# Performance work log

Measured on AMD Instinct MI355X. Metric: run time of the kernel, lower is better.

The kernel has to match this reference:

```python
import math
import jax
import jax.numpy as jnp
from jax import lax
import numpy as np

D_MODEL = 1024
BATCH = 8
SEQ = 2048
DEPTH = 2
DEC_BATCH = 128
DEC_SEQ = 1
PAST_LEN = 16384

N_EVEN = (DEPTH + 1) // 2
N_ODD = DEPTH // 2
EXPAND = 2
W_MIX = EXPAND * D_MODEL
H_A = 8
DK_A = 128
DV_A = 128
CONV_W = 4
CONV_CH_A = H_A * (2 * DK_A + DV_A)
CHUNK_A = 64
H_B = 8
DK_B = 64
DV_B = 128
CHUNK_B = 64
H_C = 4
DK_C = 128
DV_C = 256
GLA_RANK = 16
GLA_TAU = 16.0
CHUNK_C = 16
H_D = 4
DK_D = 128
DV_D = 256
CHUNK_D = 64
ROPE_BASE = 10000.0
EPS = 1e-6

EVEN_SPLIT = [CONV_CH_A, H_A, H_A, H_B * DK_B, H_B * DK_B, H_B * DV_B, 2 * H_B, H_B * DV_B, W_MIX]
ODD_SPLIT = [H_C * DK_C, H_C * DK_C, H_C * DV_C, GLA_RANK, H_D * DK_D, H_D * DK_D, H_D * DV_D, W_MIX]
P_EVEN = sum(EVEN_SPLIT)
P_ODD = sum(ODD_SPLIT)


def _split(x, sizes):
    idx = [int(i) for i in np.cumsum(sizes)[:-1]]
    return jnp.split(x, idx, axis=-1)


def _rms(x, w):
    xf = x.astype(jnp.float32)
    y = xf * lax.rsqrt(jnp.mean(xf * xf, axis=-1, keepdims=True) + EPS)
    return (y * w.astype(jnp.float32)).astype(x.dtype)


def _l2n(x):
    return x * lax.rsqrt(jnp.sum(x * x, axis=-1, keepdims=True) + EPS)


def _to_chunks(x, L):
    B, T = x.shape[:2]
    return jnp.moveaxis(x.reshape((B, T // L, L) + x.shape[2:]), 1, 0)


def _from_chunks(y):
    y = jnp.moveaxis(y, 0, 1)
    return y.reshape((y.shape[0], y.shape[1] * y.shape[2]) + y.shape[3:])


def _causal_conv(u, buf, w):
    T = u.shape[1]
    full = jnp.concatenate([buf, u], axis=1)
    y = full[:, 0:T] * w[0]
    for j in range(1, CONV_W):
        y = y + full[:, j:j + T] * w[j]
    return y, full[:, T:]


def _rotary(x, pos):
    half = x.shape[-1] // 2
    inv = ROPE_BASE ** (-jnp.arange(half, dtype=jnp.float32) / half)
    ang = pos.astype(jnp.float32)[:, None] * inv[None, :]
    cos = jnp.cos(ang)[:, None, :]
    sin = jnp.sin(ang)[:, None, :]
    x1, x2 = x[..., :half], x[..., half:]
    return jnp.concatenate([x1 * cos - x2 * sin, x1 * sin + x2 * cos], axis=-1)


def _gated_delta(q, k, v, beta, g, S0):
    L = math.gcd(q.shape[1], CHUNK_A)
    tri_incl = jnp.tril(jnp.ones((L, L), bool))
    tri_strict = jnp.tril(jnp.ones((L, L), bool), -1)
    eye = jnp.eye(L, dtype=jnp.float32)

    def step(S, inp):
        qc, kc, vc, bc, gc = inp
        bh = jnp.moveaxis(jnp.cumsum(gc, axis=1), 1, 2)
        decay = jnp.exp(jnp.where(tri_incl, bh[..., :, None] - bh[..., None, :], -jnp.inf))
        beta_h = jnp.moveaxis(bc, 1, 2)
        kk = jnp.einsum('bthd,bshd->bhts', kc, kc)
        A = jnp.where(tri_strict, decay * kk, 0.0) * beta_h[..., :, None]
        gam = jnp.exp(bh)[..., None]
        rhs = beta_h[..., None] * (jnp.moveaxis(vc, 1, 2) - gam * jnp.einsum('bthd,bhde->bhte', kc, S))
        U = lax.linalg.triangular_solve(A + eye, rhs, left_side=True, lower=True, unit_diagonal=True)
        qk = jnp.einsum('bthd,bshd->bhts', qc, kc) * decay
        o = gam * jnp.einsum('bthd,bhde->bhte', qc, S) + jnp.einsum('bhts,bhse->bhte', qk, U)
        last = bh[..., -1:]
        S_new = jnp.exp(last)[..., None] * S + jnp.einsum('bshd,bhs,bhse->bhde', kc, jnp.exp(last - bh), U)
        return S_new, jnp.moveaxis(o, 1, 2)

    S, o = lax.scan(step, S0, tuple(_to_chunks(a, L) for a in (q, k, v, beta, g)))
    return _from_chunks(o), S


def _mlstm(q, k, v, ig, fg, C0, n0, m0):
    L = math.gcd(q.shape[1], CHUNK_B)
    tri = jnp.tril(jnp.ones((L, L), bool))

    def step(carry, inp):
        C, n, m = carry
        qc, kc, vc, ic, fc = inp
        b = jnp.moveaxis(jnp.cumsum(jax.nn.log_sigmoid(fc), axis=1), 1, 2)
        ih = jnp.moveaxis(ic, 1, 2)
        D = jnp.where(tri, b[..., :, None] - b[..., None, :] + ih[..., None, :], -jnp.inf)
        w0 = b + m[..., None]
        m_t = jnp.maximum(w0, jnp.max(D, axis=-1))
        P = jnp.exp(D - m_t[..., None]) * jnp.einsum('bthd,bshd->bhts', qc, kc)
        s0 = jnp.exp(w0 - m_t)
        num = s0[..., None] * jnp.einsum('bthd,bhde->bhte', qc, C) + jnp.einsum('bhts,bshe->bhte', P, vc)
        den = s0 * jnp.einsum('bthd,bhd->bht', qc, n) + jnp.sum(P, axis=-1)
        h = num / jnp.maximum(jnp.abs(den), jnp.exp(-m_t))[..., None]
        m_end = m_t[..., -1]
        we = jnp.exp(b[..., -1:] - b + ih - m_end[..., None])
        se = jnp.exp(b[..., -1] + m - m_end)
        C_new = se[..., None, None] * C + jnp.einsum('bshd,bhs,bshe->bhde', kc, we, vc)
        n_new = se[..., None] * n + jnp.einsum('bshd,bhs->bhd', kc, we)
        return (C_new, n_new, m_end), jnp.moveaxis(h, 1, 2)

    (C, n, m), h = lax.scan(step, (C0, n0, m0), tuple(_to_chunks(a, L) for a in (q, k, v, ig, fg)))
    return _from_chunks(h), C, n, m


def _gla(q, k, v, g, S0):
    L = math.gcd(q.shape[1], CHUNK_C)
    tri = jnp.tril(jnp.ones((L, L), bool))[None, :, :, None, None]

    def step(S, inp):
        qc, kc, vc, gc = inp
        b = jnp.cumsum(gc, axis=1)
        dec = jnp.exp(jnp.where(tri, b[:, :, None] - b[:, None, :], -jnp.inf))
        att = jnp.sum(qc[:, :, None] * kc[:, None] * dec, axis=-1)
        o = jnp.einsum('bthd,bhde->bthe', qc * jnp.exp(b), S) + jnp.einsum('btsh,bshe->bthe', att, vc)
        bl = b[:, -1]
        S_new = jnp.exp(bl)[..., None] * S + jnp.einsum('bshd,bshe->bhde', kc * jnp.exp(bl[:, None] - b), vc)
        return S_new, o

    S, o = lax.scan(step, S0, tuple(_to_chunks(a, L) for a in (q, k, v, g)))
    return _from_chunks(o), S


def _retention(q, k, v, S0):
    L = math.gcd(q.shape[1], CHUNK_D)
    lg = jnp.log(1.0 - 2.0 ** (-5.0 - jnp.arange(H_D, dtype=jnp.float32)))
    idx = jnp.arange(L, dtype=jnp.float32)
    rel = idx[:, None] - idx[None, :]
    Dm = jnp.where(rel >= 0, jnp.exp(lg[:, None, None] * jnp.maximum(rel, 0.0)), 0.0)
    inner = jnp.exp(lg[None, :] * (idx[:, None] + 1.0))
    end = jnp.exp(lg[None, :] * (L - 1.0 - idx[:, None]))
    gL = jnp.exp(lg * L)

    def step(S, inp):
        qc, kc, vc = inp
        att = jnp.einsum('bthd,bshd->bhts', qc, kc) * Dm
        o = jnp.einsum('bthd,bhde->bthe', qc, S) * inner[None, :, :, None] + jnp.einsum('bhts,bshe->bthe', att, vc)
        S_new = gL[:, None, None] * S + jnp.einsum('bshd,bshe->bhde', kc * end[None, :, :, None], vc)
        return S_new, o

    S, o = lax.scan(step, S0, tuple(_to_chunks(a, L) for a in (q, k, v)))
    return _from_chunks(o), S


def _even_mixer(h, s_gdn, s_conv, s_mc, s_mn, s_mm, w_in, w_out, conv_w, a_log, dt_bias,
                gdn_norm_w, gate_b, mlstm_norm_w):
    B, T, _ = h.shape
    f32 = jnp.float32
    proj = (h @ w_in).astype(f32)
    u_a, beta_pre, a_pre, q_b, k_b, v_b, if_pre, o_pre, z = _split(proj, EVEN_SPLIT)
    u_conv, new_conv = _causal_conv(u_a, s_conv.astype(f32), conv_w.astype(f32))
    q_a, k_a, v_a = _split(jax.nn.silu(u_conv), [H_A * DK_A, H_A * DK_A, H_A * DV_A])
    q_a = _l2n(q_a.reshape(B, T, H_A, DK_A)) * (DK_A ** -0.5)
    k_a = _l2n(k_a.reshape(B, T, H_A, DK_A))
    v_a = v_a.reshape(B, T, H_A, DV_A)
    beta = jax.nn.sigmoid(beta_pre)
    g_a = -jnp.exp(a_log.astype(f32)) * jax.nn.softplus(a_pre + dt_bias.astype(f32))
    o_a, new_gdn = _gated_delta(q_a, k_a, v_a, beta, g_a, s_gdn.astype(f32))
    o_a = _rms(o_a, gdn_norm_w).reshape(B, T, H_A * DV_A)
    if_pre = if_pre + gate_b.astype(f32)
    q_b = q_b.reshape(B, T, H_B, DK_B)
    k_b = k_b.reshape(B, T, H_B, DK_B) * (DK_B ** -0.5)
    v_b = v_b.reshape(B, T, H_B, DV_B)
    h_b, new_mc, new_mn, new_mm = _mlstm(q_b, k_b, v_b, if_pre[..., :H_B], if_pre[..., H_B:],
                                         s_mc.astype(f32), s_mn.astype(f32), s_mm.astype(f32))
    h_b = jax.nn.sigmoid(o_pre) * _rms(h_b, mlstm_norm_w).reshape(B, T, H_B * DV_B)
    y = jnp.concatenate([o_a, h_b], axis=-1) * jax.nn.silu(z)
    return y.astype(h.dtype) @ w_out, new_gdn, new_conv, new_mc, new_mn, new_mm


def _odd_mixer(h, pos, s_gla, s_ret, w_in, w_out, gla_w2, gla_b2, gla_norm_w, ret_norm_w):
    B, T, _ = h.shape
    f32 = jnp.float32
    proj = (h @ w_in).astype(f32)
    q_c, k_c, v_c, g_lr, q_d, k_d, v_d, z = _split(proj, ODD_SPLIT)
    g_c = jax.nn.log_sigmoid(g_lr @ gla_w2.astype(f32) + gla_b2.astype(f32)) / GLA_TAU
    o_c, new_gla = _gla(q_c.reshape(B, T, H_C, DK_C) * (DK_C ** -0.5), k_c.reshape(B, T, H_C, DK_C),
                        v_c.reshape(B, T, H_C, DV_C), g_c.reshape(B, T, H_C, DK_C), s_gla.astype(f32))
    o_c = _rms(o_c, gla_norm_w).reshape(B, T, H_C * DV_C)
    q_d = _rotary(q_d.reshape(B, T, H_D, DK_D), pos)
    k_d = _rotary(k_d.reshape(B, T, H_D, DK_D), pos) * (DK_D ** -0.5)
    o_d, new_ret = _retention(q_d, k_d, v_d.reshape(B, T, H_D, DV_D), s_ret.astype(f32))
    o_d = _rms(o_d, ret_norm_w).reshape(B, T, H_D * DV_D)
    y = jnp.concatenate([o_c, o_d], axis=-1) * jax.nn.silu(z)
    return y.astype(h.dtype) @ w_out, new_gla, new_ret


def _trunk(x, c, pos, st_gdn, st_conv, st_mc, st_mn, st_mm, st_gla, st_ret,
           ada_w, ada_b, norm_w, ev_w_in, ev_w_out, gdn_conv_w, gdn_a_log, gdn_dt_bias, gdn_norm_w,
           mlstm_gate_b, mlstm_norm_w, od_w_in, od_w_out, gla_w2, gla_b2, gla_norm_w, ret_norm_w,
           final_norm_w):
    dt = x.dtype
    n_gdn, n_conv, n_mc, n_mn, n_mm, n_gla, n_ret = [], [], [], [], [], [], []
    cs = jax.nn.silu(c)
    for layer in range(DEPTH):
        mod = cs @ ada_w[layer] + ada_b[layer]
        shift, scale, gate = jnp.split(mod[:, None, :], 3, axis=-1)
        h = _rms(x, norm_w[layer]) * (1.0 + scale) + shift
# ... rest of the reference not shown
```

## Files before the change

kernel.hip:

```cpp
#include <hip/hip_runtime.h>
#include <hip/hip_cooperative_groups.h>
#include <cstdio>
#include <cstdint>
namespace cg = cooperative_groups;

#ifndef MK_SPLIT
#define MK_SPLIT 0
#endif

#define LAS __attribute__((address_space(3)))
typedef unsigned short bf16_t;
typedef short bf16x8 __attribute__((ext_vector_type(8)));
typedef float f32x4 __attribute__((ext_vector_type(4)));
typedef float f32x2 __attribute__((ext_vector_type(2)));
typedef float f32x3 __attribute__((ext_vector_type(3)));
typedef unsigned u32x4 __attribute__((ext_vector_type(4)));
typedef unsigned u32x2 __attribute__((ext_vector_type(2)));

constexpr int DM = 1024, NTP = 16384, NTS = 128, NTOK = NTP + NTS, MPAD = 16640, TSEQ = 2048;
constexpr int NSEQ = 136;
constexpr float EPS = 1e-6f;
constexpr int PE_MAIN = 8192, PE_PAD = 8448, PO_MAIN = 6144, PO_PAD = 6400;
constexpr int E_QA = 0, E_KA = 1024, E_VA = 2048, E_QB = 3072, E_KB = 3584, E_VB = 4096, E_OP = 5120, E_Z = 6144;
constexpr int O_QC = 0, O_KC = 512, O_VC = 1024, O_QD = 2048, O_KD = 2560, O_VD = 3072, O_Z = 4096;
// ... 193 lines not shown
#define PG8_LDB(dst, b, h) do { _Pragma("unroll") for (int n = 0; n < 2; ++n) _Pragma("unroll") for (int k = 0; k < 2; ++k) dst[n][k] = *(const LAS bf16x8*)(lds + PG8_SB(b, h) + boff + n * 2048 + k * 1024); } while (0)
#define PG8_MMA(ai, bj, At, Bt) do { __builtin_amdgcn_s_setprio(1); _Pragma("unroll") for (int m = 0; m < 4; ++m) _Pragma("unroll") for (int n = 0; n < 2; ++n) _Pragma("unroll") for (int k = 0; k < 2; ++k) \
        acc[ai][bj][m][n] = __builtin_amdgcn_mfma_f32_16x16x32_bf16(Bt[n][k], At[m][k], acc[ai][bj][m][n], 0, 0, 0); __builtin_amdgcn_s_setprio(0); } while (0)
#define PG8_WAIT_V(n) asm volatile("s_waitcnt vmcnt(" #n ")" ::: "memory")
#define PG8_WAIT_L(n) asm volatile("s_waitcnt lgkmcnt(" #n ")" ::: "memory")
#define PG8_BAR __builtin_amdgcn_s_barrier()
#define PG8_SCHED __builtin_amdgcn_sched_barrier(0)
    Unit cur, nxt; int ui = 0;
    if (!S.next(0, cur)) return;
    f32x4 acc[2][2][4][2];
#pragma unroll
    for (int a = 0; a < 2; ++a)
#pragma unroll
        for (int b = 0; b < 2; ++b)
#pragma unroll
            for (int m = 0; m < 4; ++m)
#pragma unroll
                for (int n = 0; n < 2; ++n) acc[a][b][m][n] = (f32x4){0.f, 0.f, 0.f, 0.f};
    bf16x8 At[4][2], B0[2][2], B1[2][2];
    const char* cA = (const char*)g.A + (size_t)cur.pm * tstep; const char* cB = (const char*)g.Bt + (size_t)cur.pn * tstep;
    PG8_STAGE(PG8_SB(0, 0), cB, voffB); PG8_STAGE(PG8_SA(0, 0), cA, voffA); PG8_STAGE(PG8_SB(0, 1), cB + hstep, voffB); PG8_STAGE(PG8_SA(0, 1), cA + hstep, voffA);
    if (wr == 1) PG8_BAR;
    PG8_WAIT_V(4); PG8_BAR;
    PG8_STAGE(PG8_SB(1, 0), cB + kstep, voffB); PG8_STAGE(PG8_SA(1, 0), cA + kstep, voffA); PG8_STAGE(PG8_SB(1, 1), cB + hstep + kstep, voffB);
    PG8_WAIT_V(6); PG8_BAR;
    for (;;) {
        const bool has_next = S.next(ui + 1, nxt);
        const char* nA = has_next ? (const char*)g.A + (size_t)nxt.pm * tstep : cA; const char* nB = has_next ? (const char*)g.Bt + (size_t)nxt.pn * tstep : cB;
        for (int t = 0; t < nt; t += 2) {
            const bool last = (t == nt - 2);
            const char* a1 = cA + (size_t)(t + 1) * kstep;
            const char* a2 = last ? nA : cA + (size_t)(t + 2) * kstep; const char* b2 = last ? nB : cB + (size_t)(t + 2) * kstep;
            const char* a3 = a2 + kstep; const char* b3 = b2 + kstep;
            PG8_LDB(B0, 0, 0); PG8_SCHED; PG8_LDA(At, 0, 0); PG8_STAGE(PG8_SA(1, 1), a1 + hstep, voffA);
            PG8_WAIT_L(8); PG8_BAR; PG8_WAIT_L(0); PG8_MMA(0, 0, At, B0); PG8_BAR; PG8_SCHED;
            PG8_LDB(B1, 0, 1); PG8_STAGE(PG8_SB(0, 0), b2, voffB);
            PG8_BAR; PG8_WAIT_L(0); PG8_MMA(0, 1, At, B1); PG8_BAR;
            PG8_LDA(At, 0, 1); PG8_STAGE(PG8_SA(0, 0), a2, voffA);
            PG8_BAR; PG8_WAIT_L(0); PG8_MMA(1, 0, At, B0); PG8_BAR; PG8_SCHED;
            PG8_STAGE(PG8_SB(0, 1), b2 + hstep, voffB);
            PG8_WAIT_V(6); PG8_BAR; PG8_MMA(1, 1, At, B1); PG8_BAR;
            PG8_LDB(B0, 1, 0); PG8_SCHED; PG8_LDA(At, 1, 0); PG8_STAGE(PG8_SA(0, 1), a2 + hstep, voffA);
            PG8_WAIT_L(8); PG8_BAR; PG8_WAIT_L(0); PG8_MMA(0, 0, At, B0); PG8_BAR; PG8_SCHED;
            PG8_LDB(B1, 1, 1); PG8_STAGE(PG8_SB(1, 0), b3, voffB);
            PG8_BAR; PG8_WAIT_L(0); PG8_MMA(0, 1, At, B1); PG8_BAR;
            PG8_LDA(At, 1, 1); PG8_STAGE(PG8_SA(1, 0), a3, voffA);
            PG8_BAR; PG8_WAIT_L(0); PG8_MMA(1, 0, At, B0); PG8_BAR; PG8_SCHED;
            PG8_STAGE(PG8_SB(1, 1), b3 + hstep, voffB);
            PG8_WAIT_V(6); PG8_BAR; PG8_MMA(1, 1, At, B1); PG8_BAR;
        }
        E(acc, cur, wr, wc, fr, fq);
        if (!has_next) break;
#pragma unroll
        for (int a = 0; a < 2; ++a)
#pragma unroll
            for (int b = 0; b < 2; ++b)
#pragma unroll
                for (int m = 0; m < 4; ++m)
#pragma unroll
                    for (int n = 0; n < 2; ++n) acc[a][b][m][n] = (f32x4){0.f, 0.f, 0.f, 0.f};
        cur = nxt; cA = nA; cB = nB; ++ui;
    }
    PG8_WAIT_V(0);
    if (wr == 0) PG8_BAR;
    PG8_BAR;
#undef PG8_SA
#undef PG8_SB
#undef PG8_STAGE
#undef PG8_LDA
#undef PG8_LDB
#undef PG8_MMA
#undef PG8_WAIT_V
#undef PG8_WAIT_L
#undef PG8_BAR
#undef PG8_SCHED
}
}

typedef const __attribute__((address_space(4))) Params* KP;
struct Ctx {
    int lane, wave, gw, ngw, bid, nblk, tid;
    LAS unsigned char* lds;
};
#define WSP(T, off) ((T*)(P->ws + (off)))
#define DOP(T, off) ((T*)((unsigned char*)P->out + (off)))

__device__ __forceinline__ void transpose_item(const float* W, int ldw, bf16_t* WT, int K, int k0, int n0, int mapkind, LAS float* scr, int lane) {
    const int n = n0 + (lane & 31);
    const int sc = mapkind == 0 ? map_even(n) : (mapkind == 1 ? map_odd(n) : n);
#pragma unroll
    for (int i = 0; i < 32; ++i) { const int kk = 2 * i + (lane >> 5); scr[kk * 33 + (lane & 31)] = sc >= 0 ? W[(size_t)(k0 + kk) * ldw + sc] : 0.f; }
    asm volatile("s_waitcnt lgkmcnt(0)" ::: "memory");
    const int c = lane & 7;
#pragma unroll
    for (int j = 0; j < 4; ++j) { const int nn = (lane >> 3) + 8 * j; const LAS float* s = scr + (8 * c) * 33 + nn;
        u32x4 o; o.x = pk2(s[0 * 33], s[1 * 33]); o.y = pk2(s[2 * 33], s[3 * 33]); o.z = pk2(s[4 * 33], s[5 * 33]); o.w = pk2(s[6 * 33], s[7 * 33]);
        *(u32x4*)(WT + (size_t)(n0 + nn) * K + k0 + 8 * c) = o; }
    asm volatile("s_waitcnt lgkmcnt(0)" ::: "memory");
}

__device__ __forceinline__ void prep_weights(KP P, const Ctx& C, int gw, int ngw) {
    LAS float* scr = (LAS float*)(C.lds + C.wave * 8704);
    constexpr int I_WIN0 = 16 * (PE_PAD / 32), I_WIN1 = 16 * (PO_PAD / 32), I_WOUT = 32 * 32;
    constexpr int NIT = I_WIN0 + I_WIN1 + 2 * I_WOUT;
    for (int it = gw; it < NIT; it += ngw) {
        int r = it;
        if (r < I_WIN0) { const int nb = r % (PE_PAD / 32), kb = r / (PE_PAD / 32); transpose_item(P->in[14], 8224, WSP(bf16_t, WS_WIN0), 1024, kb * 64, nb * 32, 0, scr, C.lane); continue; } r -= I_WIN0;
        if (r < I_WIN1) { const int nb = r % (PO_PAD / 32), kb = r / (PO_PAD / 32); transpose_item(P->in[22], 6160, WSP(bf16_t, WS_WIN1), 1024, kb * 64, nb * 32, 1, scr, C.lane); continue; } r -= I_WIN1;
        if (r < I_WOUT) { const int nb = r % 32, kb = r / 32; transpose_item(P->in[15], 1024, WSP(bf16_t, WS_WOUT0), 2048, kb * 64, nb * 32, 2, scr, C.lane); continue; } r -= I_WOUT;
        { const int nb = r % 32, kb = r / 32; transpose_item(P->in[23], 1024, WSP(bf16_t, WS_WOUT1), 2048, kb * 64, nb * 32, 2, scr, C.lane); }
    }
}
__device__ __forceinline__ void phase_prep0(KP P, const Ctx& C) {
    LAS float* scr = (LAS float*)(C.lds + C.wave * 8704);
    constexpr int I_ADA = 2 * 16 * 96;
    for (int r = C.gw; r < I_ADA; r += C.ngw) {
        const int l = r / (16 * 96), rr = r % (16 * 96), nb = rr % 96, kb = rr / 96;
        transpose_item(P->in[11] + (size_t)l * 1024 * 3072, 3072, WSP(bf16_t, WS_ADAT) + (size_t)l * 3072 * 1024, 1024, kb * 64, nb * 32, 2, scr, C.lane);
    }
    const int gt = C.bid * 512 + C.tid, ngt = C.nblk * 512;
    bf16_t* cbf = WSP(bf16_t, WS_CBF);
    for (int i = gt; i < 256 * 512; i += ngt) { const int row = i >> 9, c2 = (i & 511) * 2; float a = 0.f, b = 0.f;
        if (row < NSEQ) { const float* cp = row < 8 ? P->in[2] + row * 1024 : P->in[3] + (row - 8) * 1024; a = siluf_(cp[c2]); b = siluf_(cp[c2 + 1]); }
        *(unsigned*)(cbf + (size_t)row * 1024 + c2) = pk2(a, b); }
    f32x2* rope = WSP(f32x2, WS_ROPE);
    for (int i = gt; i < 2049 * 64; i += ngt) { const int p = i >> 6, fi = i & 63; const float pos = p < 2048 ? (float)p : 16384.f;
        const float inv = expf(-(float)fi * (1.f / 64.f) * 9.210340371976184f); const float ang = pos * inv;
        const double ad = (double)ang; const double n = rint(ad * 0.15915494309189535); const float rr = (float)(ad - n * 6.283185307179586);
        rope[i] = (f32x2){cosf(rr), sinf(rr)}; }
    unsigned* hz = (unsigned*)(DOP(bf16_t, DO_HBUF) + (size_t)NTOK * 1024);
    for (int i = gt; i < 128 * 512; i += ngt) hz[i] = 0u;
    unsigned* yz = (unsigned*)(WSP(bf16_t, WS_Y) + (size_t)NTOK * 2048);
    for (int i = gt; i < 128 * 1024; i += ngt) yz[i] = 0u;
}

__device__ __forceinline__ void phase_hnorm(KP P, const Ctx& C, int layer) {
    const float* mod = WSP(float, WS_MOD); const float* nw = P->in[13] + layer * 1024; bf16_t* hb = DOP(bf16_t, DO_HBUF);
    for (int tok = C.gw; tok < NTOK; tok += C.ngw) {
        const float* xr = layer == 0 ? (tok < NTP ? P->in[0] + (size_t)tok * DM : P->in[1] + (size_t)(tok - NTP) * DM) : P->out + (size_t)tok * DM;
        const int seq = tok < NTP ? (tok >> 11) : (8 + tok - NTP);
        const float* md = mod + (size_t)seq * 6144 + layer * 3072;
        f32x4 v[4]; float ss = 0.f;
#pragma unroll
        for (int j = 0; j < 4; ++j) { v[j] = ((const f32x4*)xr)[C.lane + 64 * j]; ss += v[j].x * v[j].x + v[j].y * v[j].y + v[j].z * v[j].z + v[j].w * v[j].w; }
        ss = ar64(ss); const float rstd = rsqrtf(ss * (1.f / 1024.f) + EPS);
#pragma unroll
        for (int j = 0; j < 4; ++j) { const int idx = (C.lane + 64 * j) * 4;
            const f32x4 w = *(const f32x4*)(nw + idx), sh = *(const f32x4*)(md + idx), sc = *(const f32x4*)(md + 1024 + idx);
            const f32x4 h = v[j] * rstd * w * (sc + 1.f) + sh; u32x2 o; o.x = pk2(h.x, h.y); o.y = pk2(h.z, h.w);
            *(u32x2*)(hb + (size_t)tok * 1024 + idx) = o; }
    }
}

__device__ __forceinline__ void phase_prep_even(KP P, const Ctx& C) {
    const bf16_t* proj = WSP(bf16_t, WS_PROJ); const float* G = WSP(float, WS_GATES); float* GA = WSP(float, WS_GA); float* GB = WSP(float, WS_GB);
    bf16_t* ab = DOP(bf16_t, DO_ABUF); const float* cw = P->in[16]; const int lane = C.lane;
    for (int tok = C.gw; tok < NTOK; tok += C.ngw) {
        const bool isP = tok < NTP; const int t = isP ? (tok & 2047) : 0; const int si = tok - NTP;
        if (lane < 8) { const int h = lane; const float* g = G + (size_t)tok * 32;
            const float beta = sigmoidf_(g[h]); const float a = expf(-expf(P->in[17][h]) * softplusf_(g[8 + h] + P->in[18][h]));
            GA[(size_t)tok * 32 + h * 4] = a; GA[(size_t)tok * 32 + h * 4 + 1] = beta;
            const float ig = g[16 + h] + P->in[20][h], fg = g[24 + h] + P->in[20][8 + h];
            GB[(size_t)tok * 32 + h * 4] = ig; GB[(size_t)tok * 32 + h * 4 + 1] = -softplusf_(-fg); }
#pragma unroll 1
        for (int i = 0; i < 2; ++i) {
            float val[3][8];
            u32x4 raw[3][4];
#pragma unroll
            for (int s = 0; s < 3; ++s)
#pragma unroll
                for (int j = 0; j < 4; ++j) { const int back = 3 - j; const int rowi = (isP && t >= back) ? tok - back : tok;
                    u32x4 rr = *(const u32x4*)(proj + (size_t)rowi * PE_MAIN + s * 1024 + i * 512 + lane * 8);
                    if (t < back) rr = (u32x4){0u, 0u, 0u, 0u};
                    raw[s][j] = rr; }
#pragma unroll
            for (int s = 0; s < 3; ++s) { const int c0 = s * 1024 + i * 512 + lane * 8;
                float y[8];
#pragma unroll
                for (int e = 0; e < 8; ++e) y[e] = 0.f;
#pragma unroll
                for (int j = 0; j < 4; ++j) {
                    const int back = 3 - j; float u[8];
                    if (isP || t >= back) unpack8(raw[s][j], u);
                    else if (!isP) { const float* bp = P->in[5] + ((size_t)si * 3 + (t + j)) * 3072 + c0; const f32x4 b0 = *(const f32x4*)bp, b1 = *(const f32x4*)(bp + 4);
                        u[0] = b0.x; u[1] = b0.y; u[2] = b0.z; u[3] = b0.w; u[4] = b1.x; u[5] = b1.y; u[6] = b1.z; u[7] = b1.w; }
                    else {
#pragma unroll
                        for (int e = 0; e < 8; ++e) u[e] = 0.f; }
                    const f32x4 w0 = *(const f32x4*)(cw + j * 3072 + c0), w1 = *(const f32x4*)(cw + j * 3072 + c0 + 4);
                    y[0] += w0.x * u[0]; y[1] += w0.y * u[1]; y[2] += w0.z * u[2]; y[3] += w0.w * u[3];
                    y[4] += w1.x * u[4]; y[5] += w1.y * u[5]; y[6] += w1.z * u[6]; y[7] += w1.w * u[7];
                    if (isP) { if (j == 3 && t >= 2045) { float* pc = P->out + OUT_PCONV + ((size_t)(tok >> 11) * 3 + (t - 2045)) * 3072 + c0;
                            *(f32x4*)pc = (f32x4){u[0], u[1], u[2], u[3]}; *(f32x4*)(pc + 4) = (f32x4){u[4], u[5], u[6], u[7]}; } }
                    else if (j >= 1) { float* sc = P->out + OUT_SCONV + ((size_t)si * 3 + (j - 1)) * 3072 + c0;
                        *(f32x4*)sc = (f32x4){u[0], u[1], u[2], u[3]}; *(f32x4*)(sc + 4) = (f32x4){u[4], u[5], u[6], u[7]}; }
                }
#pragma unroll
                for (int e = 0; e < 8; ++e) val[s][e] = siluf_(y[e]);
            }
            float sq = 0.f, sk = 0.f, d = 0.f;
#pragma unroll
            for (int e = 0; e < 8; ++e) { sq += val[0][e] * val[0][e]; sk += val[1][e] * val[1][e]; d += val[0][e] * val[1][e]; }
            sq = ar16(sq); sk = ar16(sk); d = ar16(d);
            const float rq = rsqrtf(sq + EPS) * 0.08838834764831845f, rk = rsqrtf(sk + EPS);
#pragma unroll
            for (int e = 0; e < 8; ++e) { val[0][e] *= rq; val[1][e] *= rk; }
            *(u32x4*)(ab + (size_t)tok * 3072 + i * 512 + lane * 8) = pack8(val[0]);
            *(u32x4*)(ab + (size_t)tok * 3072 + 1024 + i * 512 + lane * 8) = pack8(val[1]);
            *(u32x4*)(ab + (size_t)tok * 3072 + 2048 + i * 512 + lane * 8) = pack8(val[2]);
            if ((lane & 15) == 0) GA[(size_t)tok * 32 + (4 * i + (lane >> 4)) * 4 + 2] = d * rq * rk;
        }
    }
}

template <int NLANES> __device__ __forceinline__ float arN(float x) { return NLANES == 16 ? ar16(x) : (NLANES == 8 ? ar8(x) : ar4(x)); }
template <int MODE, int DKL, int DR> __device__ __forceinline__ void rec_item(KP P, int item, int lane) {
    constexpr int DK = (MODE == 1 || MODE == 4) ? 64 : 128;
    constexpr int NL = DK / DKL;
    constexpr int CW = (64 / NL) * 2;
    constexpr int DV = (MODE == 0 || MODE == 1) ? 128 : (MODE == 4 ? CW : 256);
    constexpr int NCB = DV / CW;
    constexpr int NH = (MODE >= 2 && MODE <= 3) ? 4 : 8;
    constexpr int LD = MODE == 0 ? 3072 : ((MODE == 1 || MODE == 4) ? PE_MAIN : PO_MAIN);
    const int bh = item / NCB, cb = item % NCB, b = bh / NH, h = bh % NH;
    const int r = lane & (NL - 1), dv = cb * CW + (lane / NL) * 2;
    const bf16_t* src = (MODE == 0 ? DOP(bf16_t, DO_ABUF) : WSP(bf16_t, WS_PROJ)) + (size_t)b * TSEQ * LD;
    const int ko = (MODE == 0 ? 1024 + h * 128 : (MODE == 1 || MODE == 4) ? E_KB + h * 64 : MODE == 2 ? O_KC + h * 128 : O_KD + h * 128) + r * DKL;
    const int qo = (MODE == 0 ? h * 128 : (MODE == 1 || MODE == 4) ? E_QB + h * 64 : MODE == 2 ? O_QC + h * 128 : O_QD + h * 128) + r * DKL;
    const int vo = (MODE == 0 ? 2048 + h * 128 : MODE == 1 ? E_VB + h * 128 : MODE == 2 ? O_VC + h * 256 : O_VD + h * 256) + dv;
    float* gsrc = (MODE == 0 ? WSP(float, WS_GA) : WSP(float, WS_GB)) + (size_t)b * TSEQ * 32 + h * 4;
    const float* asrc = WSP(float, WS_ALPHA) + (size_t)b * TSEQ * 512 + h * 128 + r * DKL;
    bf16_t* yb = WSP(bf16_t, WS_Y) + (size_t)b * TSEQ * 2048 + (MODE == 0 ? h * 128 : MODE == 1 ? 1024 + h * 128 : MODE == 2 ? h * 256 : 1024 + h * 256) + dv;
    const float gam = 1.f - exp2f(-5.f - (float)h);
    struct TokIn { u32x4 k0, k1, q0, q1; unsigned v; f32x4 g; f32x4 a0, a1, a2, a3; };
    f32x2 S[DKL];
#pragma unroll
    for (int i = 0; i < DKL; ++i) S[i] = (f32x2){0.f, 0.f};
    float m = 0.f, A = 1.f;
    auto load = [&](TokIn& x, int t) {
        const int tt = t;
        const bf16_t* p = src + (size_t)tt * LD;
        x.k0 = *(const u32x4*)(p + ko); x.q0 = *(const u32x4*)(p + qo);
        if (DKL == 16) { x.k1 = *(const u32x4*)(p + ko + 8); x.q1 = *(const u32x4*)(p + qo + 8); }
        if (MODE != 4) x.v = *(const unsigned*)(p + vo);
        if (MODE == 0) { const f32x3 g3 = *(const f32x3*)(gsrc + (size_t)tt * 32); x.g.x = g3.x; x.g.y = g3.y; x.g.z = g3.z; }
        if (MODE == 1 || MODE == 4) { const f32x2 g2 = *(const f32x2*)(gsrc + (size_t)tt * 32); x.g.x = g2.x; x.g.y = g2.y; }
        if (MODE == 2) { const float* ap = asrc + (size_t)tt * 512; x.a0 = *(const f32x4*)ap; x.a1 = *(const f32x4*)(ap + 4);
            if (DKL == 16) { x.a2 = *(const f32x4*)(ap + 8); x.a3 = *(const f32x4*)(ap + 12); } }
    };
    auto step = [&](const TokIn& x, int t) {
        float k[16], q[16]; unpack8(x.k0, k); unpack8(x.q0, q);
        if (DKL == 16) { unpack8(x.k1, k + 8); unpack8(x.q1, q + 8); }
        f32x2 v = {1.f, 1.f};
        if (MODE != 4) v = (f32x2){bflo(x.v), bfhi(x.v)};
        f32x2 o = {0.f, 0.f};
        if (MODE == 0) {
            const float a = x.g.x, be = x.g.y, qk = x.g.z;
            f32x2 pka[4], pqa[4];
#pragma unroll
            for (int i = 0; i < 4; ++i) { pka[i] = S[i] * k[i]; pqa[i] = S[i] * q[i]; }
#pragma unroll
            for (int i = 4; i < DKL; ++i) { pka[i & 3] += S[i] * k[i]; pqa[i & 3] += S[i] * q[i]; }
            f32x2 pk = (pka[0] + pka[1]) + (pka[2] + pka[3]), pq = (pqa[0] + pqa[1]) + (pqa[2] + pqa[3]);
            { float p0 = pk.x, p1 = pk.y, p2 = pq.x, p3 = pq.y;
              if (NL == 8) ar8x4(p0, p1, p2, p3); else if (NL == 16) ar16x4(p0, p1, p2, p3); else { p0 = arN<NL>(p0); p1 = arN<NL>(p1); p2 = arN<NL>(p2); p3 = arN<NL>(p3); }
              pk = (f32x2){p0, p1}; pq = (f32x2){p2, p3}; }
            float An = a * A;
            const f32x2 u = (v - pk * An) * be;
            o = pq * An + u * qk;
            if (An < 1e-12f) {
#pragma unroll
                for (int i = 0; i < DKL; ++i) S[i] = S[i] * An;
                An = 1.f; }
            const f32x2 uh = u * __builtin_amdgcn_rcpf(An);
#pragma unroll
            for (int i = 0; i < DKL; ++i) S[i] = S[i] + uh * k[i];
            A = An;
        } else if (MODE == 1 || MODE == 4) {
            const float ig = x.g.x, lf = x.g.y;
            const float mn = fmaxf(lf + m, ig); const float dec = __expf(lf + m - mn), isc = __expf(ig - mn) * 0.125f; m = mn;
            const f32x2 u = v * isc;
            f32x2 oa[4] = {o, o, o, o};
#pragma unroll
            for (int i = 0; i < DKL; ++i) { S[i] = S[i] * dec + u * k[i]; oa[i & 3] += S[i] * q[i]; }
            o = (oa[0] + oa[1]) + (oa[2] + oa[3]);
            o.x = arN<NL>(o.x); if (MODE == 1) o.y = arN<NL>(o.y);
        } else if (MODE == 2) {
            const float al[16] = {x.a0.x, x.a0.y, x.a0.z, x.a0.w, x.a1.x, x.a1.y, x.a1.z, x.a1.w, x.a2.x, x.a2.y, x.a2.z, x.a2.w, x.a3.x, x.a3.y, x.a3.z, x.a3.w};
            f32x2 oa[4] = {o, o, o, o};
#pragma unroll
            for (int i = 0; i < DKL; ++i) { S[i] = S[i] * al[i] + v * k[i]; oa[i & 3] += S[i] * q[i]; }
            o = (oa[0] + oa[1]) + (oa[2] + oa[3]);
            if (NL == 16) { float p0 = o.x, p1 = o.y; ar16x2(p0, p1); o = (f32x2){p0, p1}; } else { o.x = arN<NL>(o.x); o.y = arN<NL>(o.y); }
            o *= 0.08838834764831845f;
        } else {
            f32x2 oa[4] = {o, o, o, o};
#pragma unroll
            for (int i = 0; i < DKL; ++i) { S[i] = S[i] * gam + v * k[i]; oa[i & 3] += S[i] * q[i]; }
            o = (oa[0] + oa[1]) + (oa[2] + oa[3]);
            if (NL == 16) { float p0 = o.x, p1 = o.y; ar16x2(p0, p1); o = (f32x2){p0, p1}; } else { o.x = arN<NL>(o.x); o.y = arN<NL>(o.y); }
        }
        if (MODE == 4) { if (lane == 0) gsrc[(size_t)t * 32 + 2] = __builtin_amdgcn_rcpf(fmaxf(fabsf(o.x), __expf(-m))); }
        else if (r == 0) *(unsigned*)(yb + (size_t)t * 2048) = pk2(o.x, o.y);
    };
    TokIn X[DR];
#pragma unroll
    for (int d = 0; d < DR; ++d) load(X[d], d);
    for (int t0 = 0; t0 < TSEQ; t0 += DR) {
#pragma unroll
        for (int d = 0; d < DR; ++d) { const int t = t0 + d;
// ... 351 lines not shown
```

Before: 2.579 ms.

## Process prompt even-layer conv prep in 16-token strips with register sliding window

The prompt part of the even-layer prep phase (causal conv, SiLU, q/k normalisation and gate math) now gives each wave a 16-token strip and one half-channel slice. Conv weights are held in registers and a rolling window of projected rows is kept with two-row lookahead prefetch. This replaces reloading four neighbouring rows per token, removing the redundant projection reads and weight reloads. The trade-off is fewer independent work items (2048 strips instead of 16384 tokens) and a serial per-strip loop, which can reduce parallelism and latency hiding. Sample tokens keep the old per-token path.

```diff
diff --git a/kernel.hip b/kernel.hip
--- a/kernel.hip
+++ b/kernel.hip
@@ -369,10 +369,78 @@
     }
 }
 
+template <int S0, int NS> __device__ __forceinline__ void prep_even_rows(KP P, const Ctx& C, int i, int tok0, int t0) {
+    const bf16_t* proj = WSP(bf16_t, WS_PROJ); const float* G = WSP(float, WS_GATES); float* GA = WSP(float, WS_GA); float* GB = WSP(float, WS_GB);
+    bf16_t* ab = DOP(bf16_t, DO_ABUF); const float* cw = P->in[16]; const int lane = C.lane;
+    f32x4 w[NS][4][2];
+#pragma unroll
+    for (int s = 0; s < NS; ++s)
+#pragma unroll
+        for (int j = 0; j < 4; ++j) { const float* wp = cw + j * 3072 + (S0 + s) * 1024 + i * 512 + lane * 8; w[s][j][0] = *(const f32x4*)wp; w[s][j][1] = *(const f32x4*)(wp + 4); }
+    u32x4 win[NS][4];
+#pragma unroll
+    for (int s = 0; s < NS; ++s)
+#pragma unroll
+        for (int j = 0; j < 3; ++j) { u32x4 rr = {0u, 0u, 0u, 0u};
+            if (t0 != 0) rr = *(const u32x4*)(proj + (size_t)(tok0 + j - 3) * PE_MAIN + (S0 + s) * 1024 + i * 512 + lane * 8);
+            win[s][j] = rr; }
+    u32x4 nxt[NS], nx2[NS];
+#pragma unroll
+    for (int s = 0; s < NS; ++s) { nxt[s] = *(const u32x4*)(proj + (size_t)tok0 * PE_MAIN + (S0 + s) * 1024 + i * 512 + lane * 8);
+        nx2[s] = *(const u32x4*)(proj + (size_t)(tok0 + 1) * PE_MAIN + (S0 + s) * 1024 + i * 512 + lane * 8); }
+#pragma unroll 1
+    for (int tt = 0; tt < 16; ++tt) { const int tu = 0, tok = tok0 + tt, t = t0 + tt;
+#pragma unroll
+        for (int s = 0; s < NS; ++s) { if (tt > 0) { win[s][0] = win[s][1]; win[s][1] = win[s][2]; win[s][2] = win[s][3]; }
+            win[s][3] = nxt[s]; nxt[s] = nx2[s];
+            nx2[s] = *(const u32x4*)(proj + (size_t)(tok + 2) * PE_MAIN + (S0 + s) * 1024 + i * 512 + lane * 8); }
+        if (S0 == 0 && i == 0 && lane < 8) { const int h = lane; const float* g = G + (size_t)tok * 32;
+            const float beta = sigmoidf_(g[h]); const float a = expf(-expf(P->in[17][h]) * softplusf_(g[8 + h] + P->in[18][h]));
+            GA[(size_t)tok * 32 + h * 4] = a; GA[(size_t)tok * 32 + h * 4 + 1] = beta;
+            const float ig = g[16 + h] + P->in[20][h], fg = g[24 + h] + P->in[20][8 + h];
+            GB[(size_t)tok * 32 + h * 4] = ig; GB[(size_t)tok * 32 + h * 4 + 1] = -softplusf_(-fg); }
+        float val[NS][8];
+#pragma unroll
+        for (int s = 0; s < NS; ++s) { float y[8];
+#pragma unroll
+            for (int e = 0; e < 8; ++e) y[e] = 0.f;
+#pragma unroll
+            for (int j = 0; j < 4; ++j) { float u[8]; unpack8(win[s][(tu + j) & 3], u);
+                const f32x4 w0 = w[s][j][0], w1 = w[s][j][1];
+                y[0] += w0.x * u[0]; y[1] += w0.y * u[1]; y[2] += w0.z * u[2]; y[3] += w0.w * u[3];
+                y[4] += w1.x * u[4]; y[5] += w1.y * u[5]; y[6] += w1.z * u[6]; y[7] += w1.w * u[7];
+                if (j == 3 && t >= 2045) { float* pc = P->out + OUT_PCONV + ((size_t)(tok >> 11) * 3 + (t - 2045)) * 3072 + (S0 + s) * 1024 + i * 512 + lane * 8;
+                    *(f32x4*)pc = (f32x4){u[0], u[1], u[2], u[3]}; *(f32x4*)(pc + 4) = (f32x4){u[4], u[5], u[6], u[7]}; } }
+#pragma unroll
+            for (int e = 0; e < 8; ++e) val[s][e] = siluf_(y[e]); }
+        if (S0 == 0) {
+            float sq = 0.f, sk = 0.f, d = 0.f;
+#pragma unroll
+            for (int e = 0; e < 8; ++e) { sq += val[0][e] * val[0][e]; sk += val[NS - 1][e] * val[NS - 1][e]; d += val[0][e] * val[NS - 1][e]; }
+            sq = ar16(sq); sk = ar16(sk); d = ar16(d);
+            const float rq = rsqrtf(sq + EPS) * 0.08838834764831845f, rk = rsqrtf(sk + EPS);
+#pragma unroll
+            for (int e = 0; e < 8; ++e) { val[0][e] *= rq; val[NS - 1][e] *= rk; }
+            *(u32x4*)(ab + (size_t)tok * 3072 + i * 512 + lane * 8) = pack8(val[0]);
+            *(u32x4*)(ab + (size_t)tok * 3072 + 1024 + i * 512 + lane * 8) = pack8(val[NS - 1]);
+            if ((lane & 15) == 0) GA[(size_t)tok * 32 + (4 * i + (lane >> 4)) * 4 + 2] = d * rq * rk;
+        } else {
+            *(u32x4*)(ab + (size_t)tok * 3072 + 2048 + i * 512 + lane * 8) = pack8(val[0]);
+        }
+    }
+}
+__device__ __forceinline__ void phase_prep_even_prompt(KP P, const Ctx& C) {
+    for (int wi = C.gw; wi < 2048; wi += C.ngw) {
+        const int i = wi & 1, tok0 = (wi >> 1) * 16, t0 = tok0 & 2047;
+        prep_even_rows<0, 2>(P, C, i, tok0, t0);
+        prep_even_rows<2, 1>(P, C, i, tok0, t0);
+    }
+}
 __device__ __forceinline__ void phase_prep_even(KP P, const Ctx& C) {
     const bf16_t* proj = WSP(bf16_t, WS_PROJ); const float* G = WSP(float, WS_GATES); float* GA = WSP(float, WS_GA); float* GB = WSP(float, WS_GB);
     bf16_t* ab = DOP(bf16_t, DO_ABUF); const float* cw = P->in[16]; const int lane = C.lane;
-    for (int tok = C.gw; tok < NTOK; tok += C.ngw) {
+    phase_prep_even_prompt(P, C);
+    for (int tok = NTP + C.gw; tok < NTOK; tok += C.ngw) {
         const bool isP = tok < NTP; const int t = isP ? (tok & 2047) : 0; const int si = tok - NTP;
         if (lane < 8) { const int h = lane; const float* g = G + (size_t)tok * 32;
             const float beta = sigmoidf_(g[h]); const float a = expf(-expf(P->in[17][h]) * softplusf_(g[8 + h] + P->in[18][h]));
```

Result: no change. 2.575 ms (-0.1%).
